# Kernel optimization log

Measured on AMD Instinct MI355X. Metric: run time of the kernel, lower is better.

Reference implementation:

```python
"""Hybrid streaming-encoder residual block (DEPTH layers), chunk-causal.

Per layer (macaron layout, pre-RMSNorm, plain residual adds):
  h = h + 0.5 * SwiGLU_1(RMSNorm(h))
  h = h + W_out [ ChunkRelAttn(group A) || MultiScalePool(group B) ]   (parallel head groups,
        both fed by ONE combined input projection of RMSNorm(h))
  h = h + CrossAttn(RMSNorm(h), RMSNorm(mem))                          (4 heads, 256 memory tokens)
  h = h + 0.5 * SwiGLU_2(RMSNorm(h))
final RMSNorm.

Inputs:  x (BATCH, SEQ, D_MODEL) float32, mem (BATCH, 256, D_MODEL) float32, plus weights.
Output:  (BATCH, SEQ, D_MODEL).
"""
import jax, jax.numpy as jnp
from jax import lax

D_MODEL = 2048
BATCH = 16
SEQ = 2048
DEPTH = 1

CHUNK = 64
LEFT_CHUNKS = 8
BAND = (LEFT_CHUNKS + 1) * CHUNK

D_MIX = D_MODEL
D_ATTN = D_MIX // 2
ATTN_HEADS = 16
ATTN_HEAD_DIM = D_ATTN // ATTN_HEADS
REL_CLIP = 128
D_POOL = D_MIX - D_ATTN
POOL_WINDOWS = (2, 4, 8, 16)
N_POOL_GROUPS = len(POOL_WINDOWS)
POOL_GROUP_DIM = D_POOL // N_POOL_GROUPS
D_IN = 3 * D_ATTN + D_POOL

N_MEM = 256
CROSS_HEADS = 4
CROSS_HEAD_DIM = 128
D_CROSS = CROSS_HEADS * CROSS_HEAD_DIM

D_FF = ((8 * D_MODEL // 3) + 255) // 256 * 256
FFN_RES_WEIGHT = 0.5
EPS = 1e-6
NEG_INF = -1e30


def rmsnorm(x, g):
    xf = x.astype(jnp.float32)
    y = xf * lax.rsqrt(jnp.mean(xf * xf, axis=-1, keepdims=True) + EPS)
    return (y * g.astype(jnp.float32)).astype(x.dtype)


def swiglu(x, w_gate, w_up, w_down):
    return (jax.nn.silu(x @ w_gate) * (x @ w_up)) @ w_down


def chunk_rel_attention(q, k, v, rel_table):
    """q,k,v: (B, S, H, Dh). Each chunk of CHUNK queries attends to its own chunk and
    the LEFT_CHUNKS previous chunks (a BAND-long key band), plus a per-head learned bias
    indexed by the clipped relative distance (query pos - key pos)."""
    B, S, H, Dh = q.shape
    nc = S // CHUNK
    pad = LEFT_CHUNKS * CHUNK
    kp = jnp.pad(k, ((0, 0), (pad, 0), (0, 0), (0, 0)))
    vp = jnp.pad(v, ((0, 0), (pad, 0), (0, 0), (0, 0)))
    q_band = pad + jnp.arange(CHUNK)
    rel = q_band[:, None] - jnp.arange(BAND)[None, :]
    rel_idx = jnp.clip(rel, -REL_CLIP, REL_CLIP) + REL_CLIP
    bias = rel_table[:, rel_idx].astype(jnp.float32)
    scale = Dh ** -0.5
    qc = q.reshape(B, nc, CHUNK, H, Dh).transpose(1, 0, 2, 3, 4)

    def one_chunk(args):
        c, qb = args
        start = c * CHUNK
        kb = lax.dynamic_slice_in_dim(kp, start, BAND, axis=1)
        vb = lax.dynamic_slice_in_dim(vp, start, BAND, axis=1)
        s = jnp.einsum('bqhd,bkhd->bhqk', qb, kb).astype(jnp.float32) * scale + bias[None]
        valid = (start + jnp.arange(BAND)) >= pad
        s = jnp.where(valid[None, None, None, :], s, NEG_INF)
        p = jax.nn.softmax(s, axis=-1).astype(vb.dtype)
        return jnp.einsum('bhqk,bkhd->bqhd', p, vb)

    out = lax.map(one_chunk, (jnp.arange(nc), qc))
    return out.transpose(1, 0, 2, 3, 4).reshape(B, S, H * Dh)


def multiscale_pool(u, w_pool, pool_scale):
    """u: (B, S, D_POOL) split into N_POOL_GROUPS channel groups; group g takes the
    trailing mean over POOL_WINDOWS[g] frames (cumulative-sum form, fewer frames at the
    start) minus the frame itself, then a per-group linear map and per-channel scale."""
    B, S, _ = u.shape
    uf = u.astype(jnp.float32)
    cs = jnp.concatenate([jnp.zeros((B, 1, D_POOL), jnp.float32), jnp.cumsum(uf, axis=1)], axis=1)
    t = jnp.arange(S)
    diffs = []
    for g, w in enumerate(POOL_WINDOWS):
        lo = jnp.maximum(t + 1 - w, 0)
        count = (t + 1 - lo).astype(jnp.float32)
        csg = cs[..., g * POOL_GROUP_DIM:(g + 1) * POOL_GROUP_DIM]
        mean = (csg[:, 1:] - csg[:, lo]) / count[None, :, None]
        diffs.append(mean - uf[..., g * POOL_GROUP_DIM:(g + 1) * POOL_GROUP_DIM])
    d = jnp.stack(diffs, axis=2).astype(u.dtype)
    y = jnp.einsum('bsgc,gcd->bsgd', d, w_pool).reshape(B, S, D_POOL)
    return y * pool_scale


def memory_cross_attention(h, mem, w_cq, w_ckv, w_co):
    B, S, _ = h.shape
    q = (h @ w_cq).reshape(B, S, CROSS_HEADS, CROSS_HEAD_DIM)
    kv = mem @ w_ckv
    k = kv[..., :D_CROSS].reshape(B, N_MEM, CROSS_HEADS, CROSS_HEAD_DIM)
    v = kv[..., D_CROSS:].reshape(B, N_MEM, CROSS_HEADS, CROSS_HEAD_DIM)
    s = jnp.einsum('bshd,bmhd->bhsm', q, k).astype(jnp.float32) * (CROSS_HEAD_DIM ** -0.5)
    p = jax.nn.softmax(s, axis=-1).astype(v.dtype)
    o = jnp.einsum('bhsm,bmhd->bshd', p, v).reshape(B, S, D_CROSS)
    return o @ w_co


def setup_inputs(seed: int = 0) -> dict:
    key = jax.random.key(seed)
    ks = jax.random.split(key, 24)
    f32 = jnp.float32

    def w(k, shape, fan_in):
        return jax.random.normal(k, shape, f32) * (fan_in ** -0.5)

    def gain(k, shape):
        return 1.0 + 0.05 * jax.random.normal(k, shape, f32)

    L = DEPTH
    return {
        "x": jax.random.normal(ks[0], (BATCH, SEQ, D_MODEL), f32),
        "mem": jax.random.normal(ks[1], (BATCH, N_MEM, D_MODEL), f32),
        "ffn1_norm": gain(ks[2], (L, D_MODEL)),
        "ffn1_w_gate": w(ks[3], (L, D_MODEL, D_FF), D_MODEL),
        "ffn1_w_up": w(ks[4], (L, D_MODEL, D_FF), D_MODEL),
        "ffn1_w_down": w(ks[5], (L, D_FF, D_MODEL), D_FF),
        "mix_norm": gain(ks[6], (L, D_MODEL)),
        "w_in": w(ks[7], (L, D_MODEL, D_IN), D_MODEL),
        "rel_bias": 0.5 * jax.random.normal(ks[8], (L, ATTN_HEADS, 2 * REL_CLIP + 1), f32),
        "w_pool": w(ks[9], (L, N_POOL_GROUPS, POOL_GROUP_DIM, POOL_GROUP_DIM), POOL_GROUP_DIM),
        "pool_scale": gain(ks[10], (L, D_POOL)),
        "w_out": w(ks[11], (L, D_MIX, D_MODEL), D_MIX),
        "cross_norm": gain(ks[12], (L, D_MODEL)),
        "mem_norm": gain(ks[13], (L, D_MODEL)),
        "w_cq": w(ks[14], (L, D_MODEL, D_CROSS), D_MODEL),
        "w_ckv": w(ks[15], (L, D_MODEL, 2 * D_CROSS), D_MODEL),
        "w_co": w(ks[16], (L, D_CROSS, D_MODEL), D_CROSS),
        "ffn2_norm": gain(ks[17], (L, D_MODEL)),
        "ffn2_w_gate": w(ks[18], (L, D_MODEL, D_FF), D_MODEL),
        "ffn2_w_up": w(ks[19], (L, D_MODEL, D_FF), D_MODEL),
        "ffn2_w_down": w(ks[20], (L, D_FF, D_MODEL), D_FF),
        "final_norm": gain(ks[21], (D_MODEL,)),
    }


def reference(x, mem, ffn1_norm, ffn1_w_gate, ffn1_w_up, ffn1_w_down, mix_norm, w_in,
              rel_bias, w_pool, pool_scale, w_out, cross_norm, mem_norm, w_cq, w_ckv, w_co,
              ffn2_norm, ffn2_w_gate, ffn2_w_up, ffn2_w_down, final_norm):
    B, S, _ = x.shape
    h = x
    for l in range(DEPTH):
        h = h + FFN_RES_WEIGHT * swiglu(rmsnorm(h, ffn1_norm[l]), ffn1_w_gate[l], ffn1_w_up[l], ffn1_w_down[l])
        z = rmsnorm(h, mix_norm[l]) @ w_in[l]
        q = z[..., 0 * D_ATTN:1 * D_ATTN].reshape(B, S, ATTN_HEADS, ATTN_HEAD_DIM)
        k = z[..., 1 * D_ATTN:2 * D_ATTN].reshape(B, S, ATTN_HEADS, ATTN_HEAD_DIM)
        v = z[..., 2 * D_ATTN:3 * D_ATTN].reshape(B, S, ATTN_HEADS, ATTN_HEAD_DIM)
        u = z[..., 3 * D_ATTN:]
        y_attn = chunk_rel_attention(q, k, v, rel_bias[l])
        y_pool = multiscale_pool(u, w_pool[l], pool_scale[l])
        h = h + jnp.concatenate([y_attn, y_pool], axis=-1) @ w_out[l]
        h = h + memory_cross_attention(rmsnorm(h, cross_norm[l]), rmsnorm(mem, mem_norm[l]),
                                       w_cq[l], w_ckv[l], w_co[l])
        h = h + FFN_RES_WEIGHT * swiglu(rmsnorm(h, ffn2_norm[l]), ffn2_w_gate[l], ffn2_w_up[l], ffn2_w_down[l])
    return rmsnorm(h, final_norm)
```

## Files before the change

kernel.hip:

```cpp
#include <hip/hip_runtime.h>
#include <hip/hip_cooperative_groups.h>
#include <cstdio>
#include <cstdint>
namespace cg = cooperative_groups;

#define LAS __attribute__((address_space(3)))
typedef unsigned short bf16_t;
typedef short bf16x8 __attribute__((ext_vector_type(8)));
typedef float f32x4 __attribute__((ext_vector_type(4)));
typedef float f32x2 __attribute__((ext_vector_type(2)));
typedef unsigned u32x4 __attribute__((ext_vector_type(4)));
typedef unsigned u32x2 __attribute__((ext_vector_type(2)));

constexpr int BATCH = 16, SEQ = 2048, DM = 2048, MTOK = BATCH * SEQ;
constexpr int DFF = 5632, DIN = 4096, DATT = 1024, DPOOL = 1024, NMEM = 256, DCROSS = 512;
constexpr int NREL = 257;
constexpr float EPS = 1e-6f;
constexpr float LOG2E = 1.4426950408889634f;

constexpr size_t MiB = 1u << 20;
constexpr size_t WS_ROWSS = 0;
constexpr size_t WS_WGU1 = 1 * MiB, WS_WD1 = 45 * MiB, WS_WIN = 67 * MiB, WS_WP = 83 * MiB, WS_WOUT = 84 * MiB, WS_WCQ = 92 * MiB,
                 WS_WCKV = 94 * MiB, WS_WCO = 98 * MiB, WS_WGU2 = 100 * MiB, WS_WD2 = 144 * MiB;
constexpr size_t WS_HB = 166 * MiB;
constexpr size_t WS_ACT = 294 * MiB;
constexpr size_t WS_Z = 294 * MiB;
constexpr size_t WS_VT = 550 * MiB;
constexpr size_t WS_Y = 646 * MiB;
constexpr size_t WS_CQ = 646 * MiB, WS_CO = 678 * MiB;
constexpr size_t WS_DP = 774 * MiB;
constexpr size_t WS_MEMN = 838 * MiB;
constexpr size_t WS_KC = 854 * MiB;
constexpr size_t WS_VCT = 858 * MiB;
constexpr size_t WS_END = 862 * MiB;

constexpr int LDS_BYTES = 147456;

__device__ __forceinline__ unsigned cvt_pk_bf16(float lo, float hi) { unsigned r; asm volatile("v_cvt_pk_bf16_f32 %0, %1, %2" : "=v"(r) : "v"(lo), "v"(hi)); return r; }
__device__ __forceinline__ float bf_lo(unsigned w) { return __uint_as_float(w << 16); }
__device__ __forceinline__ float bf_hi(unsigned w) { return __uint_as_float(w & 0xffff0000u); }
__device__ __forceinline__ float wave_sum(float v) {
#pragma unroll
    for (int o = 1; o < 64; o <<= 1) v += __shfl_xor(v, o);
    return v;
}

namespace pg8 {
constexpr int BM = 256, BK = 64, HALF = 128, HTB = HALF * BK * 2, STAGE_BYTES = 8 * HTB, NXCD = 8, WGM = 8;
__host__ __device__ __forceinline__ int lds_byte(int r, int c) { const int st = (r >> 4) * 2 + (c >> 5), rr = r & 15, cc = c & 31, ob = rr * 64 + cc * 2; return st * 1024 + (ob ^ (((ob >> 9) & 1) << 5)); }
__host__ __device__ __forceinline__ void stage_rc(int b, int& R, int& C) { const int st = b / 1024, sb = b % 1024, swz = sb ^ (((sb >> 9) & 1) << 5); R = (st >> 1) * 16 + swz / 64; C = (st & 1) * 32 + (swz % 64) / 2; }
__host__ __device__ __forceinline__ int perm32(int rho) { const int n = rho >> 4, i = rho & 15; return 8 * (i >> 2) + 4 * n + (i & 3); }

struct Unit { int pm, pn; };
struct Gemm { const bf16_t* A; const bf16_t* Bt; int lda, ldb, K, a_pn_step; };

struct StaticOrder {
    int nM, nN, nwg, G, c;
    __device__ void init(int M, int N, int G_, int c_) { nM = M / BM; nN = N / BM; nwg = nM * nN; G = G_; c = c_; }
    __device__ bool next(int i, Unit& u) const {
        const long L = (long)i * G + c; if (L >= nwg) return false;
        int wgid = (int)L; { const int q = nwg / NXCD, r = nwg % NXCD, xcd = wgid % NXCD, off = wgid / NXCD; wgid = (xcd < r ? xcd * (q + 1) : r * (q + 1) + (xcd - r) * q) + off; }
        const int nig = WGM * nN, gid = wgid / nig, fm = gid * WGM, gsz = (nM - fm) < WGM ? (nM - fm) : WGM;
        u.pm = fm + ((wgid % nig) % gsz); u.pn = (wgid % nig) / gsz; return true;
    }
};

struct EpiBf {
    bf16_t* O; int ldc; int col_off; const float* rowss; const float* colscale; int t_lo, t_hi, t_rows, t_cols; bf16_t* VT;
    __device__ __forceinline__ void operator()(const f32x4 (&acc)[2][2][4][2], const Unit& u, int wr, int wc, int fr, int fq) const {
        const int row0 = u.pm * BM + wr * 64 + fr, cl = wc * 32 + 8 * fq;
        const bool tr = (u.pn >= t_lo) && (u.pn < t_hi);
        f32x4 cs[2][2];
#pragma unroll
        for (int bj = 0; bj < 2; ++bj)
#pragma unroll
            for (int n = 0; n < 2; ++n) cs[bj][n] = colscale ? *(const f32x4*)(colscale + u.pn * BM + bj * HALF + cl + 4 * n) : (f32x4){1.f, 1.f, 1.f, 1.f};
#pragma unroll
        for (int ai = 0; ai < 2; ++ai)
#pragma unroll
            for (int m = 0; m < 4; ++m) {
                const int row = row0 + ai * HALF + m * 16;
                const float rsc = rowss ? __builtin_amdgcn_rsqf(rowss[row] * (1.0f / DM) + EPS) : 1.0f;
#pragma unroll
                for (int bj = 0; bj < 2; ++bj) {
                    const f32x4 v0 = acc[ai][bj][m][0] * rsc * cs[bj][0], v1 = acc[ai][bj][m][1] * rsc * cs[bj][1];
                    u32x4 w; w.x = cvt_pk_bf16(v0[0], v0[1]); w.y = cvt_pk_bf16(v0[2], v0[3]); w.z = cvt_pk_bf16(v1[0], v1[1]); w.w = cvt_pk_bf16(v1[2], v1[3]);
                    if (!tr) { *(u32x4*)(O + (size_t)row * ldc + col_off + u.pn * BM + bj * HALF + cl) = w; }
                    else {
                        const int cv = (u.pn - t_lo) * BM + bj * HALF + cl, b = row / t_rows, s = row - b * t_rows;
                        bf16_t* p = VT + ((size_t)b * t_cols + cv) * t_rows + s;
                        p[0] = (bf16_t)(w.x & 0xffffu); p[(size_t)t_rows] = (bf16_t)(w.x >> 16); p[(size_t)2 * t_rows] = (bf16_t)(w.y & 0xffffu); p[(size_t)3 * t_rows] = (bf16_t)(w.y >> 16);
                        p[(size_t)4 * t_rows] = (bf16_t)(w.z & 0xffffu); p[(size_t)5 * t_rows] = (bf16_t)(w.z >> 16); p[(size_t)6 * t_rows] = (bf16_t)(w.w & 0xffffu); p[(size_t)7 * t_rows] = (bf16_t)(w.w >> 16);
                    }
                }
            }
    }
};
__device__ __forceinline__ float silu_mul(float g, float u) { return g * __builtin_amdgcn_rcpf(1.0f + __expf(-g)) * u; }
struct EpiSwiglu {
    bf16_t* O; int ldc; const float* rowss;
    __device__ __forceinline__ void operator()(const f32x4 (&acc)[2][2][4][2], const Unit& u, int wr, int wc, int fr, int fq) const {
        const int row0 = u.pm * BM + wr * 64 + fr, cl = wc * 32 + 8 * fq;
#pragma unroll
        for (int ai = 0; ai < 2; ++ai)
#pragma unroll
            for (int m = 0; m < 4; ++m) {
                const int row = row0 + ai * HALF + m * 16;
                const float rsc = __builtin_amdgcn_rsqf(rowss[row] * (1.0f / DM) + EPS);
                const f32x4 g0 = acc[ai][0][m][0] * rsc, g1 = acc[ai][0][m][1] * rsc, u0 = acc[ai][1][m][0] * rsc, u1 = acc[ai][1][m][1] * rsc;
                u32x4 w;
                w.x = cvt_pk_bf16(silu_mul(g0[0], u0[0]), silu_mul(g0[1], u0[1])); w.y = cvt_pk_bf16(silu_mul(g0[2], u0[2]), silu_mul(g0[3], u0[3]));
                w.z = cvt_pk_bf16(silu_mul(g1[0], u1[0]), silu_mul(g1[1], u1[1])); w.w = cvt_pk_bf16(silu_mul(g1[2], u1[2]), silu_mul(g1[3], u1[3]));
                *(u32x4*)(O + (size_t)row * ldc + u.pn * HALF + cl) = w;
            }
    }
};
struct EpiRes {
    const float* hin; float* hout; bf16_t* hb; float* rowss_out; float alpha;
    __device__ __forceinline__ void operator()(const f32x4 (&acc)[2][2][4][2], const Unit& u, int wr, int wc, int fr, int fq) const {
        const int row0 = u.pm * BM + wr * 64 + fr, cl = u.pn * BM + wc * 32 + 8 * fq;
#pragma unroll
        for (int ai = 0; ai < 2; ++ai)
#pragma unroll
            for (int m = 0; m < 4; ++m) {
                const int row = row0 + ai * HALF + m * 16; const size_t off = (size_t)row * DM + cl;
                float ss = 0.f;
#pragma unroll
                for (int bj = 0; bj < 2; ++bj) {
                    f32x4 h0 = *(const f32x4*)(hin + off + bj * HALF), h1 = *(const f32x4*)(hin + off + bj * HALF + 4);
                    h0 = h0 + acc[ai][bj][m][0] * alpha; h1 = h1 + acc[ai][bj][m][1] * alpha;
                    *(f32x4*)(hout + off + bj * HALF) = h0; *(f32x4*)(hout + off + bj * HALF + 4) = h1;
                    ss += (h0[0] * h0[0] + h0[1] * h0[1]) + (h0[2] * h0[2] + h0[3] * h0[3]) + (h1[0] * h1[0] + h1[1] * h1[1]) + (h1[2] * h1[2] + h1[3] * h1[3]);
                    if (hb) { u32x4 w; w.x = cvt_pk_bf16(h0[0], h0[1]); w.y = cvt_pk_bf16(h0[2], h0[3]); w.z = cvt_pk_bf16(h1[0], h1[1]); w.w = cvt_pk_bf16(h1[2], h1[3]); *(u32x4*)(hb + off + bj * HALF) = w; }
                }
                ss += __shfl_xor(ss, 16); ss += __shfl_xor(ss, 32);
                if (fq == 0) unsafeAtomicAdd(rowss_out + row, ss);
                asm volatile("" ::: "memory");
            }
    }
};

template <class Epi, bool ALIGN_EPI = true>
__device__ __forceinline__ void gemm_phase(LAS unsigned char* lds, const Gemm g, const StaticOrder& S, const Epi& E) {
    const int tid = threadIdx.x, wid = __builtin_amdgcn_readfirstlane(tid >> 6), lane = tid & 63, wr = wid >> 2, wc = wid & 3, fr = lane & 15, fq = lane >> 4;
    const int K = g.K, nt = K / BK;
    unsigned voffA[2], voffB[2];
#pragma unroll
    for (int i = 0; i < 2; ++i) { int R, C; stage_rc(tid * 16 + i * 8192, R, C); const int Rb = (R & ~31) + perm32(R & 31);
        voffA[i] = (unsigned)(R * g.lda + C) * 2u; voffB[i] = (unsigned)(Rb * g.ldb + C) * 2u; }
    const size_t kstep = (size_t)(BK * 2);
    const size_t hstepA = (size_t)HALF * g.lda * 2, hstepB = (size_t)HALF * g.ldb * 2;
    const size_t tstepA = 2 * hstepA, tstepB = 2 * hstepB;
    const unsigned ldsw = (unsigned)wid * 1024u;
    const int aoff = lds_byte(wr * 64 + fr, fq * 8), boff = lds_byte(wc * 32 + fr, fq * 8);
#define PG8_SA(b, h) (((b) * 2 + (h)) * HTB)
#define PG8_SB(b, h) ((4 + (b) * 2 + (h)) * HTB)
#define PG8_STAGE(bufoff, gbase, voff) do { _Pragma("unroll") for (int _i = 0; _i < 2; ++_i) \
        __builtin_amdgcn_global_load_lds((const unsigned*)((const char*)(gbase) + (voff)[_i]), (LAS unsigned*)(lds + (bufoff) + ldsw + _i * 8192), 16, 0, 0); } while (0)
#define PG8_LDA(dst, b, h) do { _Pragma("unroll") for (int m = 0; m < 4; ++m) _Pragma("unroll") for (int k = 0; k < 2; ++k) dst[m][k] = *(const LAS bf16x8*)(lds + PG8_SA(b, h) + aoff + m * 2048 + k * 1024); } while (0)
#define PG8_LDB(dst, b, h) do { _Pragma("unroll") for (int n = 0; n < 2; ++n) _Pragma("unroll") for (int k = 0; k < 2; ++k) dst[n][k] = *(const LAS bf16x8*)(lds + PG8_SB(b, h) + boff + n * 2048 + k * 1024); } while (0)
#define PG8_MMA(ai, bj, At, Bt) do { __builtin_amdgcn_s_setprio(1); _Pragma("unroll") for (int m = 0; m < 4; ++m) _Pragma("unroll") for (int n = 0; n < 2; ++n) _Pragma("unroll") for (int k = 0; k < 2; ++k) \
        acc[ai][bj][m][n] = __builtin_amdgcn_mfma_f32_16x16x32_bf16(Bt[n][k], At[m][k], acc[ai][bj][m][n], 0, 0, 0); __builtin_amdgcn_s_setprio(0); } while (0)
#define PG8_WAIT_V(n) asm volatile("s_waitcnt vmcnt(" #n ")" ::: "memory")
#define PG8_WAIT_L(n) asm volatile("s_waitcnt lgkmcnt(" #n ")" ::: "memory")
#define PG8_BAR __builtin_amdgcn_s_barrier()
#define PG8_SCHED __builtin_amdgcn_sched_barrier(0)
    Unit cur, nxt; int ui = 0;
    if (!S.next(0, cur)) return;
    f32x4 acc[2][2][4][2];
#pragma unroll
    for (int a = 0; a < 2; ++a)
#pragma unroll
        for (int b = 0; b < 2; ++b)
#pragma unroll
            for (int m = 0; m < 4; ++m)
#pragma unroll
                for (int n = 0; n < 2; ++n) acc[a][b][m][n] = (f32x4){0.f, 0.f, 0.f, 0.f};
    bf16x8 At[4][2], B0[2][2], B1[2][2];
    const char* cA = (const char*)g.A + (size_t)cur.pm * tstepA + (size_t)cur.pn * g.a_pn_step; const char* cB = (const char*)g.Bt + (size_t)cur.pn * tstepB;
    PG8_STAGE(PG8_SB(0, 0), cB, voffB); PG8_STAGE(PG8_SB(0, 1), cB + hstepB, voffB); PG8_STAGE(PG8_SA(0, 0), cA, voffA); PG8_STAGE(PG8_SA(0, 1), cA + hstepA, voffA);
    if (wr == 1) PG8_BAR;
    PG8_WAIT_V(2); PG8_BAR;
    PG8_STAGE(PG8_SB(1, 0), cB + kstep, voffB); PG8_STAGE(PG8_SA(1, 0), cA + kstep, voffA); PG8_STAGE(PG8_SB(1, 1), cB + hstepB + kstep, voffB);
    PG8_WAIT_V(6); PG8_BAR;
    for (;;) {
        const bool has_next = S.next(ui + 1, nxt);
        const char* nA = has_next ? (const char*)g.A + (size_t)nxt.pm * tstepA + (size_t)nxt.pn * g.a_pn_step : cA; const char* nB = has_next ? (const char*)g.Bt + (size_t)nxt.pn * tstepB : cB;
        for (int t = 0; t < nt; t += 2) {
            const bool last = (t == nt - 2);
            const char* a1 = cA + (size_t)(t + 1) * kstep;
            const char* a2 = last ? nA : cA + (size_t)(t + 2) * kstep; const char* b2 = last ? nB : cB + (size_t)(t + 2) * kstep;
            const char* a3 = a2 + kstep; const char* b3 = b2 + kstep;
            PG8_LDB(B0, 0, 0); PG8_LDB(B1, 0, 1); PG8_SCHED; PG8_LDA(At, 0, 0); PG8_STAGE(PG8_SA(1, 1), a1 + hstepA, voffA);
            PG8_WAIT_V(8); PG8_WAIT_L(0); PG8_BAR; PG8_MMA(0, 0, At, B0); PG8_MMA(0, 1, At, B1); PG8_BAR; PG8_SCHED;
            PG8_LDA(At, 0, 1); PG8_STAGE(PG8_SB(0, 0), b2, voffB); PG8_STAGE(PG8_SB(0, 1), b2 + hstepB, voffB); PG8_STAGE(PG8_SA(0, 0), a2, voffA);
            PG8_WAIT_V(8); PG8_WAIT_L(0); PG8_BAR; PG8_MMA(1, 0, At, B0); PG8_MMA(1, 1, At, B1); PG8_BAR; PG8_SCHED;
            PG8_LDB(B0, 1, 0); PG8_LDB(B1, 1, 1); PG8_SCHED; PG8_LDA(At, 1, 0); PG8_STAGE(PG8_SA(0, 1), a2 + hstepA, voffA);
            PG8_WAIT_V(8); PG8_WAIT_L(0); PG8_BAR; PG8_MMA(0, 0, At, B0); PG8_MMA(0, 1, At, B1); PG8_BAR; PG8_SCHED;
            PG8_LDA(At, 1, 1); PG8_STAGE(PG8_SB(1, 0), b3, voffB); PG8_STAGE(PG8_SB(1, 1), b3 + hstepB, voffB); PG8_STAGE(PG8_SA(1, 0), a3, voffA);
            PG8_WAIT_V(8); PG8_WAIT_L(0); PG8_BAR; PG8_MMA(1, 0, At, B0); PG8_MMA(1, 1, At, B1); PG8_BAR; PG8_SCHED;
        }
        if constexpr (ALIGN_EPI) { if (wr == 0) PG8_BAR; }
        E(acc, cur, wr, wc, fr, fq);
        if (!has_next) break;
#pragma unroll
        for (int a = 0; a < 2; ++a)
#pragma unroll
            for (int b = 0; b < 2; ++b)
#pragma unroll
                for (int m = 0; m < 4; ++m)
#pragma unroll
                    for (int n = 0; n < 2; ++n) acc[a][b][m][n] = (f32x4){0.f, 0.f, 0.f, 0.f};
        cur = nxt; cA = nA; cB = nB; ++ui;
        if constexpr (ALIGN_EPI) { if (wr == 1) PG8_BAR; }
    }
    PG8_WAIT_V(0);
    if constexpr (!ALIGN_EPI) { if (wr == 0) PG8_BAR; }
    PG8_BAR;
#undef PG8_SA
#undef PG8_SB
#undef PG8_STAGE
#undef PG8_LDA
#undef PG8_LDB
#undef PG8_MMA
#undef PG8_WAIT_V
#undef PG8_WAIT_L
#undef PG8_BAR
#undef PG8_SCHED
}
}

template <int DH, bool BIAS, int NT, bool PF>
__device__ __forceinline__ void attn_wave32(const bf16_t* __restrict__ Qp, int ldq, const bf16_t* __restrict__ Kp, int ldk, const bf16_t* __restrict__ Vp, int ldv,
                                            bf16_t* __restrict__ Op, int ldo, int ntiles, float sc, const LAS float* tab, int rel_base, int lane) {
    constexpr int KS = DH / 32, DT = DH / 16;
    const int fr = lane & 15, fq = lane >> 4;
    bf16x8 qf[NT][KS];
#pragma unroll
    for (int nt = 0; nt < NT; ++nt)
#pragma unroll
        for (int ks = 0; ks < KS; ++ks) qf[nt][ks] = *(const bf16x8*)(Qp + (size_t)(nt * 16 + fr) * ldq + ks * 32 + fq * 8);
    f32x4 o[DT][NT];
#pragma unroll
    for (int dt = 0; dt < DT; ++dt)
#pragma unroll
        for (int nt = 0; nt < NT; ++nt) o[dt][nt] = (f32x4){0.f, 0.f, 0.f, 0.f};
    float mrun[NT], lrun[NT];
#pragma unroll
    for (int nt = 0; nt < NT; ++nt) { mrun[nt] = -1e30f; lrun[nt] = 0.f; }
    const bf16_t* kbase = Kp + (size_t)(8 * (fr >> 2) + (fr & 3)) * ldk + fq * 8;
    const bf16_t* vbase = Vp + (size_t)fr * ldv + fq * 8;
    bf16x8 kf[4][KS];
    if (PF) {
#pragma unroll
        for (int mt = 0; mt < 4; ++mt)
#pragma unroll
            for (int ks = 0; ks < KS; ++ks) kf[mt][ks] = *(const bf16x8*)(kbase + (size_t)((mt >> 1) * 32 + 4 * (mt & 1)) * ldk + ks * 32);
    }
#pragma nounroll
    for (int t = 0; t < ntiles; ++t) {
        bf16x8 vf[DT][2];
        if (PF) {
#pragma unroll
            for (int dt = 0; dt < DT; ++dt)
#pragma unroll
                for (int kb = 0; kb < 2; ++kb) vf[dt][kb] = *(const bf16x8*)(vbase + (size_t)(dt * 16) * ldv + t * 64 + kb * 32);
        } else {
#pragma unroll
            for (int mt = 0; mt < 4; ++mt)
#pragma unroll
                for (int ks = 0; ks < KS; ++ks) kf[mt][ks] = *(const bf16x8*)(kbase + (size_t)(t * 64 + (mt >> 1) * 32 + 4 * (mt & 1)) * ldk + ks * 32);
        }
        f32x4 s[4][NT];
#pragma unroll
        for (int mt = 0; mt < 4; ++mt)
#pragma unroll
            for (int nt = 0; nt < NT; ++nt) {
                s[mt][nt] = (f32x4){0.f, 0.f, 0.f, 0.f};
#pragma unroll
                for (int ks = 0; ks < KS; ++ks) s[mt][nt] = __builtin_amdgcn_mfma_f32_16x16x32_bf16(kf[mt][ks], qf[nt][ks], s[mt][nt], 0, 0, 0);
            }
        if (PF) {
            const int tn = (t + 1 < ntiles) ? t + 1 : t;
#pragma unroll
            for (int mt = 0; mt < 4; ++mt)
#pragma unroll
                for (int ks = 0; ks < KS; ++ks) kf[mt][ks] = *(const bf16x8*)(kbase + (size_t)(tn * 64 + (mt >> 1) * 32 + 4 * (mt & 1)) * ldk + ks * 32);
        }
        bf16x8 pf[NT][2];
        const int relt = rel_base - 64 * t;
        const bool cbias = BIAS && (relt - 63 >= 128);
#pragma unroll
        for (int nt = 0; nt < NT; ++nt) {
            float mloc = -1e30f;
#pragma unroll
            for (int mt = 0; mt < 4; ++mt)
#pragma unroll
                for (int j = 0; j < 4; ++j) {
                    float v = s[mt][nt][j] * sc;
                    if (BIAS) {
                        if (cbias) v += tab[256];
                        else { int rel = relt + (nt * 16 + fr) - ((mt >> 1) * 32 + 8 * fq + 4 * (mt & 1) + j); rel = rel < -128 ? -128 : (rel > 128 ? 128 : rel); v += tab[rel + 128]; }
                    }
                    s[mt][nt][j] = v; mloc = fmaxf(mloc, v);
                }
            mloc = fmaxf(mloc, __shfl_xor(mloc, 16)); mloc = fmaxf(mloc, __shfl_xor(mloc, 32));
            const float mnew = fmaxf(mrun[nt], mloc), alpha = __builtin_amdgcn_exp2f(mrun[nt] - mnew);
            mrun[nt] = mnew;
            float ls = 0.f;
#pragma unroll
            for (int mt = 0; mt < 4; ++mt)
#pragma unroll
                for (int j = 0; j < 4; ++j) { const float p = __builtin_amdgcn_exp2f(s[mt][nt][j] - mnew); s[mt][nt][j] = p; ls += p; }
            lrun[nt] = lrun[nt] * alpha + ls;
#pragma unroll
            for (int dt = 0; dt < DT; ++dt) o[dt][nt] = o[dt][nt] * alpha;
#pragma unroll
            for (int kb = 0; kb < 2; ++kb) {
                u32x4 w; w.x = cvt_pk_bf16(s[2 * kb][nt][0], s[2 * kb][nt][1]); w.y = cvt_pk_bf16(s[2 * kb][nt][2], s[2 * kb][nt][3]);
                w.z = cvt_pk_bf16(s[2 * kb + 1][nt][0], s[2 * kb + 1][nt][1]); w.w = cvt_pk_bf16(s[2 * kb + 1][nt][2], s[2 * kb + 1][nt][3]);
                pf[nt][kb] = __builtin_bit_cast(bf16x8, w);
            }
        }
        if (!PF) {
            asm volatile("" ::: "memory");
#pragma unroll
            for (int dt = 0; dt < DT; ++dt)
#pragma unroll
                for (int kb = 0; kb < 2; ++kb) vf[dt][kb] = *(const bf16x8*)(vbase + (size_t)(dt * 16) * ldv + t * 64 + kb * 32);
        }
#pragma unroll
        for (int dt = 0; dt < DT; ++dt)
#pragma unroll
            for (int nt = 0; nt < NT; ++nt)
#pragma unroll
                for (int kb = 0; kb < 2; ++kb) o[dt][nt] = __builtin_amdgcn_mfma_f32_16x16x32_bf16(vf[dt][kb], pf[nt][kb], o[dt][nt], 0, 0, 0);
    }
#pragma unroll
    for (int nt = 0; nt < NT; ++nt) {
        float l = lrun[nt]; l += __shfl_xor(l, 16); l += __shfl_xor(l, 32);
        const float inv = 1.0f / l;
#pragma unroll
        for (int dt = 0; dt < DT; ++dt) {
            const f32x4 v = o[dt][nt] * inv; u32x2 w; w.x = cvt_pk_bf16(v[0], v[1]); w.y = cvt_pk_bf16(v[2], v[3]);
            *(u32x2*)(Op + (size_t)(nt * 16 + fr) * ldo + dt * 16 + 4 * fq) = w;
        }
    }
}

struct Params {
    const float* x; const float* mem;
    const float* ffn1_norm; const float* ffn1_wg; const float* ffn1_wu; const float* ffn1_wd;
    const float* mix_norm; const float* w_in; const float* rel_bias; const float* w_pool; const float* pool_scale; const float* w_out;
    const float* cross_norm; const float* mem_norm; const float* w_cq; const float* w_ckv; const float* w_co;
    const float* ffn2_norm; const float* ffn2_wg; const float* ffn2_wu; const float* ffn2_wd; const float* final_norm;
    float* out; unsigned char* ws;
};

__device__ __forceinline__ void p0_transpose_item(const float* __restrict__ W, int K, int N, bf16_t* __restrict__ WT, int mode, int row_off, const float* __restrict__ gain, LAS float* scr, int item, int lane) {
    const int nblk = N / 32, kb = item / nblk, nb = item - kb * nblk, k0 = 64 * kb, n0 = 32 * nb;
#pragma unroll 8
    for (int i = 0; i < 32; ++i) { const int kk = 2 * i + (lane >> 5); const float gk = gain ? gain[k0 + kk] : 1.0f; scr[kk * 33 + (lane & 31)] = W[(size_t)(k0 + kk) * N + n0 + (lane & 31)] * gk; }
    asm volatile("s_waitcnt lgkmcnt(0)" ::: "memory");
    const int c = lane & 7;
    const int d0 = (mode == 0) ? (row_off + n0) : ((n0 >> 7) * 256 + (n0 & 127) + (mode == 2 ? 128 : 0));
#pragma unroll
    for (int j = 0; j < 4; ++j) { const int n = (lane >> 3) + 8 * j; const LAS float* s = scr + (8 * c) * 33 + n;
        u32x4 o; o.x = cvt_pk_bf16(s[0 * 33], s[1 * 33]); o.y = cvt_pk_bf16(s[2 * 33], s[3 * 33]); o.z = cvt_pk_bf16(s[4 * 33], s[5 * 33]); o.w = cvt_pk_bf16(s[6 * 33], s[7 * 33]);
        *(u32x4*)(WT + (size_t)(d0 + n) * K + k0 + 8 * c) = o; }
    asm volatile("s_waitcnt lgkmcnt(0)" ::: "memory");
}

__global__ void __launch_bounds__(512, 2) fwd_megakernel(Params P) {
    extern __shared__ __attribute__((aligned(16))) unsigned char lds_raw[];
    cg::grid_group grid = cg::this_grid();
    LAS unsigned char* lds = (LAS unsigned char*)lds_raw;
    const int tid = threadIdx.x, lane = tid & 63, wave = __builtin_amdgcn_readfirstlane(tid >> 6);
    const int G = gridDim.x, bx = blockIdx.x;
    const int gw = bx * 8 + wave, NGW = G * 8;
    unsigned char* ws = P.ws;
    float* rowss = (float*)(ws + WS_ROWSS);
    bf16_t* Wgu1 = (bf16_t*)(ws + WS_WGU1); bf16_t* Wd1 = (bf16_t*)(ws + WS_WD1); bf16_t* Win = (bf16_t*)(ws + WS_WIN); bf16_t* Wp = (bf16_t*)(ws + WS_WP);
    bf16_t* Wout = (bf16_t*)(ws + WS_WOUT); bf16_t* Wcq = (bf16_t*)(ws + WS_WCQ); bf16_t* Wckv = (bf16_t*)(ws + WS_WCKV); bf16_t* Wco = (bf16_t*)(ws + WS_WCO);
    bf16_t* Wgu2 = (bf16_t*)(ws + WS_WGU2); bf16_t* Wd2 = (bf16_t*)(ws + WS_WD2);
    bf16_t* HB = (bf16_t*)(ws + WS_HB); bf16_t* ACT = (bf16_t*)(ws + WS_ACT); bf16_t* Z = (bf16_t*)(ws + WS_Z); bf16_t* VT = (bf16_t*)(ws + WS_VT);
    bf16_t* Y = (bf16_t*)(ws + WS_Y); bf16_t* CQ = (bf16_t*)(ws + WS_CQ); bf16_t* CO = (bf16_t*)(ws + WS_CO); bf16_t* DP = (bf16_t*)(ws + WS_DP);
    bf16_t* MEMN = (bf16_t*)(ws + WS_MEMN); bf16_t* KC = (bf16_t*)(ws + WS_KC); bf16_t* VCT = (bf16_t*)(ws + WS_VCT);

#define RUN_GEMM(EPI, gM, gN, gdesc, edesc) do { pg8::StaticOrder S_; S_.init((gM), (gN), G, bx); pg8::gemm_phase<EPI>(lds, (gdesc), S_, (edesc)); } while (0)

    {
        LAS float* scr = (LAS float*)(lds + wave * 16384);
        constexpr int I_G = (DM / 64) * (DFF / 32), I_D = (DFF / 64) * (DM / 32), I_IN = (DM / 64) * (DIN / 32), I_P = (256 / 64) * (256 / 32), I_O = (DM / 64) * (DM / 32),
                      I_CQ = (DM / 64) * (DCROSS / 32), I_CKV = (DM / 64) * (2 * DCROSS / 32), I_CO = (DCROSS / 64) * (DM / 32);
        constexpr int NITEMS = 4 * I_G + 2 * I_D + I_IN + 4 * I_P + I_O + I_CQ + I_CKV + I_CO;
        for (int it = gw; it < NITEMS; it += NGW) {
            int r = it;
            if (r < I_G) { p0_transpose_item(P.ffn1_wg, DM, DFF, Wgu1, 1, 0, P.ffn1_norm, scr, r, lane); continue; } r -= I_G;
            if (r < I_G) { p0_transpose_item(P.ffn1_wu, DM, DFF, Wgu1, 2, 0, P.ffn1_norm, scr, r, lane); continue; } r -= I_G;
            if (r < I_D) { p0_transpose_item(P.ffn1_wd, DFF, DM, Wd1, 0, 0, nullptr, scr, r, lane); continue; } r -= I_D;
            if (r < I_G) { p0_transpose_item(P.ffn2_wg, DM, DFF, Wgu2, 1, 0, P.ffn2_norm, scr, r, lane); continue; } r -= I_G;
            if (r < I_G) { p0_transpose_item(P.ffn2_wu, DM, DFF, Wgu2, 2, 0, P.ffn2_norm, scr, r, lane); continue; } r -= I_G;
            if (r < I_D) { p0_transpose_item(P.ffn2_wd, DFF, DM, Wd2, 0, 0, nullptr, scr, r, lane); continue; } r -= I_D;
            if (r < I_IN) { p0_transpose_item(P.w_in, DM, DIN, Win, 0, 0, P.mix_norm, scr, r, lane); continue; } r -= I_IN;
            if (r < 4 * I_P) { const int gi = r / I_P; p0_transpose_item(P.w_pool + (size_t)gi * 65536, 256, 256, Wp, 0, gi * 256, nullptr, scr, r - gi * I_P, lane); continue; } r -= 4 * I_P;
            if (r < I_O) { p0_transpose_item(P.w_out, DM, DM, Wout, 0, 0, nullptr, scr, r, lane); continue; } r -= I_O;
            if (r < I_CQ) { p0_transpose_item(P.w_cq, DM, DCROSS, Wcq, 0, 0, P.cross_norm, scr, r, lane); continue; } r -= I_CQ;
            if (r < I_CKV) { p0_transpose_item(P.w_ckv, DM, 2 * DCROSS, Wckv, 0, 0, nullptr, scr, r, lane); continue; } r -= I_CKV;
            p0_transpose_item(P.w_co, DCROSS, DM, Wco, 0, 0, nullptr, scr, r, lane);
        }
        for (int i = bx * 512 + tid; i < 4 * MTOK; i += G * 512) rowss[MTOK + i] = 0.f;
        for (int m = gw; m < MTOK; m += NGW) {
            const f32x4* xr = (const f32x4*)(P.x + (size_t)m * DM) + lane; u32x2* o8 = (u32x2*)(HB + (size_t)m * DM) + lane; float s = 0.f;
#pragma unroll
            for (int j = 0; j < 8; ++j) { const f32x4 v = xr[64 * j]; s += (v[0] * v[0] + v[1] * v[1]) + (v[2] * v[2] + v[3] * v[3]); u32x2 w; w.x = cvt_pk_bf16(v[0], v[1]); w.y = cvt_pk_bf16(v[2], v[3]); o8[64 * j] = w; }
            s = wave_sum(s); if (lane == 0) rowss[m] = s;
        }
        for (int m = gw; m < BATCH * NMEM; m += NGW) {
            const f32x4* xr = (const f32x4*)(P.mem + (size_t)m * DM) + lane; const f32x4* gr = (const f32x4*)P.mem_norm + lane; u32x2* o8 = (u32x2*)(MEMN + (size_t)m * DM) + lane;
            f32x4 v[8]; float s = 0.f;
#pragma unroll
            for (int j = 0; j < 8; ++j) { v[j] = xr[64 * j]; s += (v[j][0] * v[j][0] + v[j][1] * v[j][1]) + (v[j][2] * v[j][2] + v[j][3] * v[j][3]); }
            const float rs = __builtin_amdgcn_rsqf(wave_sum(s) * (1.0f / DM) + EPS);
#pragma unroll
            for (int j = 0; j < 8; ++j) { const f32x4 gg = gr[64 * j]; const f32x4 y = v[j] * rs * gg; u32x2 w; w.x = cvt_pk_bf16(y[0], y[1]); w.y = cvt_pk_bf16(y[2], y[3]); o8[64 * j] = w; }
        }
    }
    grid.sync();
    RUN_GEMM(pg8::EpiSwiglu, MTOK, 2 * DFF, (pg8::Gemm{HB, Wgu1, DM, DM, DM, 0}), (pg8::EpiSwiglu{ACT, DFF, rowss}));
    RUN_GEMM(pg8::EpiBf, BATCH * NMEM, 2 * DCROSS, (pg8::Gemm{MEMN, Wckv, DM, DM, DM, 0}), (pg8::EpiBf{KC, DCROSS, 0, nullptr, nullptr, 2, 4, NMEM, DCROSS, VCT}));
    grid.sync();
    RUN_GEMM(pg8::EpiRes, MTOK, DM, (pg8::Gemm{ACT, Wd1, DFF, DFF, DFF, 0}), (pg8::EpiRes{P.x, P.out, HB, rowss + 1 * MTOK, 0.5f}));
    grid.sync();
    RUN_GEMM(pg8::EpiBf, MTOK, DIN, (pg8::Gemm{HB, Win, DM, DM, DM, 0}), (pg8::EpiBf{Z, DIN, 0, rowss + 1 * MTOK, nullptr, 8, 12, SEQ, DATT, VT}));
    grid.sync();
    {
        for (int task = gw; task < (MTOK / 64) * 4; task += NGW) {
            const int gi = task & 3, rt = task >> 2, sub = lane >> 5, cgi = lane & 31, w = 2 << gi;
            const int t0 = rt * 64 + sub * 32, tpos = t0 & (SEQ - 1);
            const bf16_t* up = Z + (size_t)t0 * DIN + 3 * DATT + gi * 256 + cgi * 8;
            bf16_t* dp = DP + (size_t)t0 * DPOOL + gi * 256 + cgi * 8;
            float sum[8];
#pragma unroll
            for (int e = 0; e < 8; ++e) sum[e] = 0.f;
            for (int i = 1; i < w; ++i) if (tpos - i >= 0) { const u32x4 v = *(const u32x4*)(up - (size_t)i * DIN);
                sum[0] += bf_lo(v.x); sum[1] += bf_hi(v.x); sum[2] += bf_lo(v.y); sum[3] += bf_hi(v.y); sum[4] += bf_lo(v.z); sum[5] += bf_hi(v.z); sum[6] += bf_lo(v.w); sum[7] += bf_hi(v.w); }
            for (int r = 0; r < 32; ++r) {
                const u32x4 v = *(const u32x4*)(up + (size_t)r * DIN);
                float cur[8] = {bf_lo(v.x), bf_hi(v.x), bf_lo(v.y), bf_hi(v.y), bf_lo(v.z), bf_hi(v.z), bf_lo(v.w), bf_hi(v.w)};
                const int have = tpos + r + 1; const float inv = 1.0f / (float)(have < w ? have : w);
                float d[8];
#pragma unroll
                for (int e = 0; e < 8; ++e) { sum[e] += cur[e]; d[e] = sum[e] * inv - cur[e]; }
                u32x4 o; o.x = cvt_pk_bf16(d[0], d[1]); o.y = cvt_pk_bf16(d[2], d[3]); o.z = cvt_pk_bf16(d[4], d[5]); o.w = cvt_pk_bf16(d[6], d[7]);
                *(u32x4*)(dp + (size_t)r * DPOOL) = o;
                if (have >= w) { const u32x4 q = *(const u32x4*)(up + (ptrdiff_t)(r - w + 1) * DIN);
                    sum[0] -= bf_lo(q.x); sum[1] -= bf_hi(q.x); sum[2] -= bf_lo(q.y); sum[3] -= bf_hi(q.y); sum[4] -= bf_lo(q.z); sum[5] -= bf_hi(q.z); sum[6] -= bf_lo(q.w); sum[7] -= bf_hi(q.w); }
            }
        }
        LAS float* tab = (LAS float*)lds;
        for (int bh = bx; bh < BATCH * 16; bh += G) {
            const int b = bh >> 4, h = bh & 15;
            __syncthreads();
            for (int i = tid; i < NREL; i += 512) tab[i] = P.rel_bias[h * NREL + i] * LOG2E;
            __syncthreads();
#pragma nounroll
            for (int i = 0; i < 8; ++i) {
                const int c = i * 4 + (wave >> 1), half = wave & 1, j0 = c < 8 ? 8 - c : 0, kstart = (c - 8 + j0) * 64;
                const size_t qrow = (size_t)b * SEQ + c * 64 + half * 32;
#ifndef NO_ATT5
                attn_wave32<64, true, 2, true>(Z + qrow * DIN + h * 64, DIN, Z + ((size_t)b * SEQ + kstart) * DIN + DATT + h * 64, DIN,
                                      VT + ((size_t)b * DATT + h * 64) * SEQ + kstart, SEQ, Y + qrow * DM + h * 64, DM, 9 - j0, 0.125f * LOG2E, tab, half * 32 + (8 - j0) * 64, lane);
#endif
            }
        }
        __syncthreads();
    }
    grid.sync();
    RUN_GEMM(pg8::EpiBf, MTOK, DPOOL, (pg8::Gemm{DP, Wp, DPOOL, 256, 256, 512}), (pg8::EpiBf{Y, DM, DATT, nullptr, P.pool_scale, 0, 0, 1, 1, nullptr}));
    grid.sync();
    RUN_GEMM(pg8::EpiRes, MTOK, DM, (pg8::Gemm{Y, Wout, DM, DM, DM, 0}), (pg8::EpiRes{P.out, P.out, HB, rowss + 2 * MTOK, 1.0f}));
    grid.sync();
    RUN_GEMM(pg8::EpiBf, MTOK, DCROSS, (pg8::Gemm{HB, Wcq, DM, DM, DM, 0}), (pg8::EpiBf{CQ, DCROSS, 0, rowss + 2 * MTOK, nullptr, 0, 0, 1, 1, nullptr}));
    grid.sync();
    {
        for (int it = bx; it < BATCH * 16; it += G) {
            const int b = it >> 4, sub = it & 15;
#pragma nounroll
            for (int r = 0; r < 4; ++r) {
                const int wu = r * 8 + wave, head = wu & 3, qblk = wu >> 2;
                const size_t qrow = (size_t)b * SEQ + sub * 128 + qblk * 16;
#ifndef NO_ATT9
                attn_wave32<128, false, 1, false>(CQ + qrow * DCROSS + head * 128, DCROSS, KC + (size_t)b * NMEM * DCROSS + head * 128, DCROSS,
                                        VCT + ((size_t)b * DCROSS + head * 128) * NMEM, NMEM, CO + qrow * DCROSS + head * 128, DCROSS, 4, 0.08838834764831845f * LOG2E, nullptr, 0, lane);
#endif
            }
        }
    }
    grid.sync();
    RUN_GEMM(pg8::EpiRes, MTOK, DM, (pg8::Gemm{CO, Wco, DCROSS, DCROSS, DCROSS, 0}), (pg8::EpiRes{P.out, P.out, HB, rowss + 3 * MTOK, 1.0f}));
    grid.sync();
    RUN_GEMM(pg8::EpiSwiglu, MTOK, 2 * DFF, (pg8::Gemm{HB, Wgu2, DM, DM, DM, 0}), (pg8::EpiSwiglu{ACT, DFF, rowss + 3 * MTOK}));
    grid.sync();
    RUN_GEMM(pg8::EpiRes, MTOK, DM, (pg8::Gemm{ACT, Wd2, DFF, DFF, DFF, 0}), (pg8::EpiRes{P.out, P.out, nullptr, rowss + 4 * MTOK, 0.5f}));
    grid.sync();
    {
        const float* rs4 = rowss + 4 * MTOK;
        for (int m = gw; m < MTOK; m += NGW) {
            f32x4* xr = (f32x4*)(P.out + (size_t)m * DM) + lane; const f32x4* gr = (const f32x4*)P.final_norm + lane;
            const float rs = __builtin_amdgcn_rsqf(rs4[m] * (1.0f / DM) + EPS);
#pragma unroll
            for (int j = 0; j < 8; ++j) { const f32x4 v = xr[64 * j]; xr[64 * j] = v * rs * gr[64 * j]; }
        }
    }
#undef RUN_GEMM
}

extern "C" void kernel_launch(void* const* d_in, const int* in_sizes, int n_in, void* d_out, int out_size, void* d_ws, size_t ws_size, hipStream_t stream) {
    static int grid_blocks = 0;
    if (grid_blocks == 0) {
        if (n_in != 22 || in_sizes[0] != MTOK * DM || out_size != MTOK * DM || ws_size < WS_END) {
            fprintf(stderr, "kernel_launch: unexpected shapes (n_in %d, in0 %d, out %d, ws %zu)\n", n_in, n_in > 0 ? in_sizes[0] : -1, out_size, ws_size); grid_blocks = -1; return; }
        int dev = 0, cus = 0, per_cu = 0;
        hipGetDevice(&dev);
        hipDeviceGetAttribute(&cus, hipDeviceAttributeMultiprocessorCount, dev);
        if (hipFuncSetAttribute((const void*)fwd_megakernel, hipFuncAttributeMaxDynamicSharedMemorySize, LDS_BYTES) != hipSuccess) { fprintf(stderr, "kernel_launch: hipFuncSetAttribute failed\n"); grid_blocks = -1; return; }
        if (hipOccupancyMaxActiveBlocksPerMultiprocessor(&per_cu, (const void*)fwd_megakernel, 512, LDS_BYTES) != hipSuccess || per_cu < 1) { fprintf(stderr, "kernel_launch: occupancy query gave %d\n", per_cu); per_cu = 1; }
        (void)hipGetLastError();
        grid_blocks = cus * per_cu;
    }
    if (grid_blocks < 0) return;
    Params p{};
    const float* const* in = (const float* const*)d_in;
    p.x = in[0]; p.mem = in[1]; p.ffn1_norm = in[2]; p.ffn1_wg = in[3]; p.ffn1_wu = in[4]; p.ffn1_wd = in[5]; p.mix_norm = in[6]; p.w_in = in[7]; p.rel_bias = in[8];
    p.w_pool = in[9]; p.pool_scale = in[10]; p.w_out = in[11]; p.cross_norm = in[12]; p.mem_norm = in[13]; p.w_cq = in[14]; p.w_ckv = in[15]; p.w_co = in[16];
    p.ffn2_norm = in[17]; p.ffn2_wg = in[18]; p.ffn2_wu = in[19]; p.ffn2_wd = in[20]; p.final_norm = in[21];
    p.out = (float*)d_out; p.ws = (unsigned char*)d_ws;
    void* args[] = {&p};
    hipError_t e = hipLaunchCooperativeKernel((const void*)fwd_megakernel, dim3(grid_blocks), dim3(512), args, LDS_BYTES, stream);
    if (e != hipSuccess) fprintf(stderr, "cooperative launch failed: %s (grid %d)\n", hipGetErrorString(e), grid_blocks);
}
```

Baseline: 6.048 ms.

## Keep residual stream in bf16, prefetch epilogue loads, double-buffer attention V, batch pooling loads

The residual epilogues stop reading and writing the fp32 residual stream. After the first FFN they read and write only the bf16 copy, with software-pipelined row loads, and the final norm reads that bf16 buffer. The change also preloads the row sum-of-squares values in the bf16 and SwiGLU epilogues, double-buffers V fragments in the attention inner loop, and batches the pooling loads eight rows at a time. Keeping the residual in bf16 cuts a large amount of fp32 traffic but rounds the residual to bf16 at every layer, which lowers precision. REP_* macros for repeat-timing experiments are also added; with the defaults each phase runs once.

```diff
diff --git a/kernel.hip b/kernel.hip
--- a/kernel.hip
+++ b/kernel.hip
@@ -34,6 +34,27 @@
 constexpr size_t WS_VCT = 858 * MiB;
 constexpr size_t WS_END = 862 * MiB;
 
+#ifndef REP_G1NULL
+#define REP_G1NULL 0
+#endif
+#ifndef REP_SYNC
+#define REP_SYNC 0
+#endif
+#ifndef REP_G2
+#define REP_G2 0
+#endif
+#ifndef REP_P0
+#define REP_P0 1
+#endif
+#ifndef REP_G1
+#define REP_G1 1
+#endif
+#ifndef REP_ATT
+#define REP_ATT 1
+#endif
+#ifndef REP_G3
+#define REP_G3 1
+#endif
 constexpr int LDS_BYTES = 147456;
 
 __device__ __forceinline__ unsigned cvt_pk_bf16(float lo, float hi) { unsigned r; asm volatile("v_cvt_pk_bf16_f32 %0, %1, %2" : "=v"(r) : "v"(lo), "v"(hi)); return r; }
@@ -70,17 +91,20 @@
     __device__ __forceinline__ void operator()(const f32x4 (&acc)[2][2][4][2], const Unit& u, int wr, int wc, int fr, int fq) const {
         const int row0 = u.pm * BM + wr * 64 + fr, cl = wc * 32 + 8 * fq;
         const bool tr = (u.pn >= t_lo) && (u.pn < t_hi);
-        f32x4 cs[2][2];
+        f32x4 cs[2][2]; float rsv[8];
 #pragma unroll
         for (int bj = 0; bj < 2; ++bj)
 #pragma unroll
             for (int n = 0; n < 2; ++n) cs[bj][n] = colscale ? *(const f32x4*)(colscale + u.pn * BM + bj * HALF + cl + 4 * n) : (f32x4){1.f, 1.f, 1.f, 1.f};
+#pragma unroll
+        for (int i = 0; i < 8; ++i) rsv[i] = rowss ? rowss[row0 + (i >> 2) * HALF + (i & 3) * 16] : 0.f;
+        asm volatile("" ::: "memory");
 #pragma unroll
         for (int ai = 0; ai < 2; ++ai)
 #pragma unroll
             for (int m = 0; m < 4; ++m) {
                 const int row = row0 + ai * HALF + m * 16;
-                const float rsc = rowss ? __builtin_amdgcn_rsqf(rowss[row] * (1.0f / DM) + EPS) : 1.0f;
+                const float rsc = rowss ? __builtin_amdgcn_rsqf(rsv[ai * 4 + m] * (1.0f / DM) + EPS) : 1.0f;
 #pragma unroll
                 for (int bj = 0; bj < 2; ++bj) {
                     const f32x4 v0 = acc[ai][bj][m][0] * rsc * cs[bj][0], v1 = acc[ai][bj][m][1] * rsc * cs[bj][1];
@@ -101,12 +125,16 @@
     bf16_t* O; int ldc; const float* rowss;
     __device__ __forceinline__ void operator()(const f32x4 (&acc)[2][2][4][2], const Unit& u, int wr, int wc, int fr, int fq) const {
         const int row0 = u.pm * BM + wr * 64 + fr, cl = wc * 32 + 8 * fq;
+        float rsv[8];
+#pragma unroll
+        for (int i = 0; i < 8; ++i) rsv[i] = rowss[row0 + (i >> 2) * HALF + (i & 3) * 16];
+        asm volatile("" ::: "memory");
 #pragma unroll
         for (int ai = 0; ai < 2; ++ai)
 #pragma unroll
             for (int m = 0; m < 4; ++m) {
                 const int row = row0 + ai * HALF + m * 16;
-                const float rsc = __builtin_amdgcn_rsqf(rowss[row] * (1.0f / DM) + EPS);
+                const float rsc = __builtin_amdgcn_rsqf(rsv[ai * 4 + m] * (1.0f / DM) + EPS);
                 const f32x4 g0 = acc[ai][0][m][0] * rsc, g1 = acc[ai][0][m][1] * rsc, u0 = acc[ai][1][m][0] * rsc, u1 = acc[ai][1][m][1] * rsc;
                 u32x4 w;
                 w.x = cvt_pk_bf16(silu_mul(g0[0], u0[0]), silu_mul(g0[1], u0[1])); w.y = cvt_pk_bf16(silu_mul(g0[2], u0[2]), silu_mul(g0[3], u0[3]));
@@ -115,34 +143,57 @@
             }
     }
 };
-struct EpiRes {
-    const float* hin; float* hout; bf16_t* hb; float* rowss_out; float alpha;
+template <bool F32IN> struct EpiRes {
+    const float* hin_f; bf16_t* hb; float* rowss_out; float alpha;
+    static constexpr int DEPTH = F32IN ? 2 : 4, NV = F32IN ? 4 : 2;
+    __device__ __forceinline__ void ld(f32x4 (&hv)[4], size_t off) const {
+        if (F32IN) { hv[0] = *(const f32x4*)(hin_f + off); hv[1] = *(const f32x4*)(hin_f + off + 4); hv[2] = *(const f32x4*)(hin_f + off + HALF); hv[3] = *(const f32x4*)(hin_f + off + HALF + 4); }
+        else { hv[0] = __builtin_bit_cast(f32x4, *(const u32x4*)(hb + off)); hv[1] = __builtin_bit_cast(f32x4, *(const u32x4*)(hb + off + HALF)); }
+    }
     __device__ __forceinline__ void operator()(const f32x4 (&acc)[2][2][4][2], const Unit& u, int wr, int wc, int fr, int fq) const {
         const int row0 = u.pm * BM + wr * 64 + fr, cl = u.pn * BM + wc * 32 + 8 * fq;
+        f32x4 hv[DEPTH][4];
+#pragma unroll
+        for (int gi = 0; gi < DEPTH; ++gi) ld(hv[gi], (size_t)(row0 + (gi >> 2) * HALF + (gi & 3) * 16) * DM + cl);
+#pragma unroll
+        for (int gi = 0; gi < 8; ++gi) {
+            const int ai = gi >> 2, m = gi & 3, cb = gi % DEPTH;
+            asm volatile("" ::: "memory");
+            const int row = row0 + ai * HALF + m * 16; const size_t off = (size_t)row * DM + cl;
+            float ss = 0.f;
+            u32x4 wv[2];
+#pragma unroll
+            for (int bj = 0; bj < 2; ++bj) {
+                f32x4 o0, o1;
+                if (F32IN) { o0 = hv[cb][2 * bj]; o1 = hv[cb][2 * bj + 1]; }
+                else { const u32x4 q = __builtin_bit_cast(u32x4, hv[cb][bj]); o0 = (f32x4){bf_lo(q.x), bf_hi(q.x), bf_lo(q.y), bf_hi(q.y)}; o1 = (f32x4){bf_lo(q.z), bf_hi(q.z), bf_lo(q.w), bf_hi(q.w)}; }
+                const f32x4 h0 = o0 + acc[ai][bj][m][0] * alpha, h1 = o1 + acc[ai][bj][m][1] * alpha;
+                ss += (h0[0] * h0[0] + h0[1] * h0[1]) + (h0[2] * h0[2] + h0[3] * h0[3]) + (h1[0] * h1[0] + h1[1] * h1[1]) + (h1[2] * h1[2] + h1[3] * h1[3]);
+                wv[bj].x = cvt_pk_bf16(h0[0], h0[1]); wv[bj].y = cvt_pk_bf16(h0[2], h0[3]); wv[bj].z = cvt_pk_bf16(h1[0], h1[1]); wv[bj].w = cvt_pk_bf16(h1[2], h1[3]);
+            }
+            if (gi + DEPTH < 8) ld(hv[cb], (size_t)(row0 + ((gi + DEPTH) >> 2) * HALF + ((gi + DEPTH) & 3) * 16) * DM + cl);
+            *(u32x4*)(hb + off) = wv[0]; *(u32x4*)(hb + off + HALF) = wv[1];
+            ss += __shfl_xor(ss, 16); ss += __shfl_xor(ss, 32);
+            if (rowss_out && fq == 0) unsafeAtomicAdd(rowss_out + row, ss);
+        }
+    }
+};
+
+struct EpiNull {
+    __device__ __forceinline__ void operator()(const f32x4 (&acc)[2][2][4][2], const Unit& u, int wr, int wc, int fr, int fq) const {
 #pragma unroll
         for (int ai = 0; ai < 2; ++ai)
 #pragma unroll
-            for (int m = 0; m < 4; ++m) {
-                const int row = row0 + ai * HALF + m * 16; const size_t off = (size_t)row * DM + cl;
-                float ss = 0.f;
-#pragma unroll
-                for (int bj = 0; bj < 2; ++bj) {
-                    f32x4 h0 = *(const f32x4*)(hin + off + bj * HALF), h1 = *(const f32x4*)(hin + off + bj * HALF + 4);
-                    h0 = h0 + acc[ai][bj][m][0] * alpha; h1 = h1 + acc[ai][bj][m][1] * alpha;
-                    *(f32x4*)(hout + off + bj * HALF) = h0; *(f32x4*)(hout + off + bj * HALF + 4) = h1;
-                    ss += (h0[0] * h0[0] + h0[1] * h0[1]) + (h0[2] * h0[2] + h0[3] * h0[3]) + (h1[0] * h1[0] + h1[1] * h1[1]) + (h1[2] * h1[2] + h1[3] * h1[3]);
-                    if (hb) { u32x4 w; w.x = cvt_pk_bf16(h0[0], h0[1]); w.y = cvt_pk_bf16(h0[2], h0[3]); w.z = cvt_pk_bf16(h1[0], h1[1]); w.w = cvt_pk_bf16(h1[2], h1[3]); *(u32x4*)(hb + off + bj * HALF) = w; }
-                }
-                ss += __shfl_xor(ss, 16); ss += __shfl_xor(ss, 32);
-                if (fq == 0) unsafeAtomicAdd(rowss_out + row, ss);
-                asm volatile("" ::: "memory");
-            }
+            for (int bj = 0; bj < 2; ++bj)
+#pragma unroll
+                for (int m = 0; m < 4; ++m) asm volatile("" :: "v"(acc[ai][bj][m][0]), "v"(acc[ai][bj][m][1]));
     }
 };
 
 template <class Epi, bool ALIGN_EPI = true>
 __device__ __forceinline__ void gemm_phase(LAS unsigned char* lds, const Gemm g, const StaticOrder& S, const Epi& E) {
-    const int tid = threadIdx.x, wid = __builtin_amdgcn_readfirstlane(tid >> 6), lane = tid & 63, wr = wid >> 2, wc = wid & 3, fr = lane & 15, fq = lane >> 4;
+    int tid_l = threadIdx.x; asm volatile("" : "+v"(tid_l));
+    const int tid = tid_l, wid = __builtin_amdgcn_readfirstlane(tid >> 6), lane = tid & 63, wr = wid >> 2, wc = wid & 3, fr = lane & 15, fq = lane >> 4;
     const int K = g.K, nt = K / BK;
     unsigned voffA[2], voffB[2];
 #pragma unroll
@@ -234,6 +285,7 @@
 __device__ __forceinline__ void attn_wave32(const bf16_t* __restrict__ Qp, int ldq, const bf16_t* __restrict__ Kp, int ldk, const bf16_t* __restrict__ Vp, int ldv,
                                             bf16_t* __restrict__ Op, int ldo, int ntiles, float sc, const LAS float* tab, int rel_base, int lane) {
     constexpr int KS = DH / 32, DT = DH / 16;
+    asm volatile("" : "+v"(lane));
     const int fr = lane & 15, fq = lane >> 4;
     bf16x8 qf[NT][KS];
 #pragma unroll
@@ -250,92 +302,56 @@
     for (int nt = 0; nt < NT; ++nt) { mrun[nt] = -1e30f; lrun[nt] = 0.f; }
     const bf16_t* kbase = Kp + (size_t)(8 * (fr >> 2) + (fr & 3)) * ldk + fq * 8;
     const bf16_t* vbase = Vp + (size_t)fr * ldv + fq * 8;
-    bf16x8 kf[4][KS];
-    if (PF) {
-#pragma unroll
-        for (int mt = 0; mt < 4; ++mt)
-#pragma unroll
-            for (int ks = 0; ks < KS; ++ks) kf[mt][ks] = *(const bf16x8*)(kbase + (size_t)((mt >> 1) * 32 + 4 * (mt & 1)) * ldk + ks * 32);
-    }
+    bf16x8 kf[4][KS], vfA[DT][2], vfB[DT][2];
+#define ATT_LOADK(tt) do { _Pragma("unroll") for (int mt = 0; mt < 4; ++mt) _Pragma("unroll") for (int ks = 0; ks < KS; ++ks) \
+        kf[mt][ks] = *(const bf16x8*)(kbase + (size_t)((tt) * 64 + (mt >> 1) * 32 + 4 * (mt & 1)) * ldk + ks * 32); } while (0)
+#define ATT_LOADV(dst, tt) do { _Pragma("unroll") for (int dt = 0; dt < DT; ++dt) _Pragma("unroll") for (int kb = 0; kb < 2; ++kb) \
+        dst[dt][kb] = *(const bf16x8*)(vbase + (size_t)(dt * 16) * ldv + (tt) * 64 + kb * 32); } while (0)
+#define ATT_BODY(t, vcur, vnext) do { \
+        const int tn_ = ((t) + 1 < ntiles) ? (t) + 1 : (t); \
+        if (PF) ATT_LOADV(vnext, tn_); else ATT_LOADK(t); \
+        f32x4 s[4][NT]; \
+        _Pragma("unroll") for (int mt = 0; mt < 4; ++mt) _Pragma("unroll") for (int nt = 0; nt < NT; ++nt) { s[mt][nt] = (f32x4){0.f, 0.f, 0.f, 0.f}; \
+            _Pragma("unroll") for (int ks = 0; ks < KS; ++ks) s[mt][nt] = __builtin_amdgcn_mfma_f32_16x16x32_bf16(kf[mt][ks], qf[nt][ks], s[mt][nt], 0, 0, 0); } \
+        if (PF) ATT_LOADK(tn_); \
+        bf16x8 pf[NT][2]; \
+        const int relt = rel_base - 64 * (t); \
+        const bool cbias = BIAS && (relt - 63 >= 128); \
+        _Pragma("unroll") for (int nt = 0; nt < NT; ++nt) { \
+            float mloc = -1e30f; \
+            _Pragma("unroll") for (int mt = 0; mt < 4; ++mt) _Pragma("unroll") for (int j = 0; j < 4; ++j) { \
+                float v = s[mt][nt][j] * sc; \
+                if (BIAS) { if (cbias) v += tab[256]; \
+                    else { int rel = relt + (nt * 16 + fr) - ((mt >> 1) * 32 + 8 * fq + 4 * (mt & 1) + j); rel = rel < -128 ? -128 : (rel > 128 ? 128 : rel); v += tab[rel + 128]; } } \
+                s[mt][nt][j] = v; mloc = fmaxf(mloc, v); } \
+            mloc = fmaxf(mloc, __shfl_xor(mloc, 16)); mloc = fmaxf(mloc, __shfl_xor(mloc, 32)); \
+            const float mnew = fmaxf(mrun[nt], mloc), alpha = __builtin_amdgcn_exp2f(mrun[nt] - mnew); \
+            mrun[nt] = mnew; \
+            float ls = 0.f; \
+            _Pragma("unroll") for (int mt = 0; mt < 4; ++mt) _Pragma("unroll") for (int j = 0; j < 4; ++j) { const float p = __builtin_amdgcn_exp2f(s[mt][nt][j] - mnew); s[mt][nt][j] = p; ls += p; } \
+            lrun[nt] = lrun[nt] * alpha + ls; \
+            _Pragma("unroll") for (int dt = 0; dt < DT; ++dt) o[dt][nt] = o[dt][nt] * alpha; \
+            _Pragma("unroll") for (int kb = 0; kb < 2; ++kb) { \
+                u32x4 w; w.x = cvt_pk_bf16(s[2 * kb][nt][0], s[2 * kb][nt][1]); w.y = cvt_pk_bf16(s[2 * kb][nt][2], s[2 * kb][nt][3]); \
+                w.z = cvt_pk_bf16(s[2 * kb + 1][nt][0], s[2 * kb + 1][nt][1]); w.w = cvt_pk_bf16(s[2 * kb + 1][nt][2], s[2 * kb + 1][nt][3]); \
+                pf[nt][kb] = __builtin_bit_cast(bf16x8, w); } } \
+        if (!PF) { asm volatile("" ::: "memory"); ATT_LOADV(vcur, t); } \
+        _Pragma("unroll") for (int dt = 0; dt < DT; ++dt) _Pragma("unroll") for (int nt = 0; nt < NT; ++nt) _Pragma("unroll") for (int kb = 0; kb < 2; ++kb) \
+            o[dt][nt] = __builtin_amdgcn_mfma_f32_16x16x32_bf16(vcur[dt][kb], pf[nt][kb], o[dt][nt], 0, 0, 0); \
+    } while (0)
+    if (PF) { ATT_LOADK(0); ATT_LOADV(vfA, 0);
 #pragma nounroll
-    for (int t = 0; t < ntiles; ++t) {
-        bf16x8 vf[DT][2];
-        if (PF) {
-#pragma unroll
-            for (int dt = 0; dt < DT; ++dt)
-#pragma unroll
-                for (int kb = 0; kb < 2; ++kb) vf[dt][kb] = *(const bf16x8*)(vbase + (size_t)(dt * 16) * ldv + t * 64 + kb * 32);
-        } else {
-#pragma unroll
-            for (int mt = 0; mt < 4; ++mt)
-#pragma unroll
-                for (int ks = 0; ks < KS; ++ks) kf[mt][ks] = *(const bf16x8*)(kbase + (size_t)(t * 64 + (mt >> 1) * 32 + 4 * (mt & 1)) * ldk + ks * 32);
-        }
-        f32x4 s[4][NT];
-#pragma unroll
-        for (int mt = 0; mt < 4; ++mt)
-#pragma unroll
-            for (int nt = 0; nt < NT; ++nt) {
-                s[mt][nt] = (f32x4){0.f, 0.f, 0.f, 0.f};
-#pragma unroll
-                for (int ks = 0; ks < KS; ++ks) s[mt][nt] = __builtin_amdgcn_mfma_f32_16x16x32_bf16(kf[mt][ks], qf[nt][ks], s[mt][nt], 0, 0, 0);
-            }
-        if (PF) {
-            const int tn = (t + 1 < ntiles) ? t + 1 : t;
-#pragma unroll
-            for (int mt = 0; mt < 4; ++mt)
-#pragma unroll
-                for (int ks = 0; ks < KS; ++ks) kf[mt][ks] = *(const bf16x8*)(kbase + (size_t)(tn * 64 + (mt >> 1) * 32 + 4 * (mt & 1)) * ldk + ks * 32);
-        }
-        bf16x8 pf[NT][2];
-        const int relt = rel_base - 64 * t;
-        const bool cbias = BIAS && (relt - 63 >= 128);
-#pragma unroll
-        for (int nt = 0; nt < NT; ++nt) {
-            float mloc = -1e30f;
-#pragma unroll
-            for (int mt = 0; mt < 4; ++mt)
-#pragma unroll
-                for (int j = 0; j < 4; ++j) {
-                    float v = s[mt][nt][j] * sc;
-                    if (BIAS) {
-                        if (cbias) v += tab[256];
-                        else { int rel = relt + (nt * 16 + fr) - ((mt >> 1) * 32 + 8 * fq + 4 * (mt & 1) + j); rel = rel < -128 ? -128 : (rel > 128 ? 128 : rel); v += tab[rel + 128]; }
-                    }
-                    s[mt][nt][j] = v; mloc = fmaxf(mloc, v);
-                }
-            mloc = fmaxf(mloc, __shfl_xor(mloc, 16)); mloc = fmaxf(mloc, __shfl_xor(mloc, 32));
-            const float mnew = fmaxf(mrun[nt], mloc), alpha = __builtin_amdgcn_exp2f(mrun[nt] - mnew);
-            mrun[nt] = mnew;
-            float ls = 0.f;
-#pragma unroll
-            for (int mt = 0; mt < 4; ++mt)
-#pragma unroll
-                for (int j = 0; j < 4; ++j) { const float p = __builtin_amdgcn_exp2f(s[mt][nt][j] - mnew); s[mt][nt][j] = p; ls += p; }
-            lrun[nt] = lrun[nt] * alpha + ls;
-#pragma unroll
-            for (int dt = 0; dt < DT; ++dt) o[dt][nt] = o[dt][nt] * alpha;
-#pragma unroll
-            for (int kb = 0; kb < 2; ++kb) {
-                u32x4 w; w.x = cvt_pk_bf16(s[2 * kb][nt][0], s[2 * kb][nt][1]); w.y = cvt_pk_bf16(s[2 * kb][nt][2], s[2 * kb][nt][3]);
-                w.z = cvt_pk_bf16(s[2 * kb + 1][nt][0], s[2 * kb + 1][nt][1]); w.w = cvt_pk_bf16(s[2 * kb + 1][nt][2], s[2 * kb + 1][nt][3]);
-                pf[nt][kb] = __builtin_bit_cast(bf16x8, w);
-            }
-        }
-        if (!PF) {
-            asm volatile("" ::: "memory");
-#pragma unroll
-            for (int dt = 0; dt < DT; ++dt)
-#pragma unroll
-                for (int kb = 0; kb < 2; ++kb) vf[dt][kb] = *(const bf16x8*)(vbase + (size_t)(dt * 16) * ldv + t * 64 + kb * 32);
-        }
-#pragma unroll
-        for (int dt = 0; dt < DT; ++dt)
-#pragma unroll
-            for (int nt = 0; nt < NT; ++nt)
-#pragma unroll
-                for (int kb = 0; kb < 2; ++kb) o[dt][nt] = __builtin_amdgcn_mfma_f32_16x16x32_bf16(vf[dt][kb], pf[nt][kb], o[dt][nt], 0, 0, 0);
-    }
+        for (int t = 0; t < ntiles; t += 2) {
+            ATT_BODY(t, vfA, vfB);
+            if (t + 1 < ntiles) ATT_BODY(t + 1, vfB, vfA);
+        }
+    } else {
+#pragma nounroll
+        for (int t = 0; t < ntiles; ++t) ATT_BODY(t, vfA, vfB);
+    }
+#undef ATT_BODY
+#undef ATT_LOADK
+#undef ATT_LOADV
 #pragma unroll
     for (int nt = 0; nt < NT; ++nt) {
         float l = lrun[nt]; l += __shfl_xor(l, 16); l += __shfl_xor(l, 32);
@@ -371,6 +387,28 @@
     asm volatile("s_waitcnt lgkmcnt(0)" ::: "memory");
 }
 
+#define rowss ((float*)(P.ws + WS_ROWSS))
+#define Wgu1 ((bf16_t*)(P.ws + WS_WGU1))
+#define Wd1 ((bf16_t*)(P.ws + WS_WD1))
+#define Win ((bf16_t*)(P.ws + WS_WIN))
+#define Wp ((bf16_t*)(P.ws + WS_WP))
+#define Wout ((bf16_t*)(P.ws + WS_WOUT))
+#define Wcq ((bf16_t*)(P.ws + WS_WCQ))
+#define Wckv ((bf16_t*)(P.ws + WS_WCKV))
+#define Wco ((bf16_t*)(P.ws + WS_WCO))
+#define Wgu2 ((bf16_t*)(P.ws + WS_WGU2))
+#define Wd2 ((bf16_t*)(P.ws + WS_WD2))
+#define HB ((bf16_t*)(P.ws + WS_HB))
+#define ACT ((bf16_t*)(P.ws + WS_ACT))
+#define Z ((bf16_t*)(P.ws + WS_Z))
+#define VT ((bf16_t*)(P.ws + WS_VT))
+#define Y ((bf16_t*)(P.ws + WS_Y))
+#define CQ ((bf16_t*)(P.ws + WS_CQ))
+#define CO ((bf16_t*)(P.ws + WS_CO))
+#define DP ((bf16_t*)(P.ws + WS_DP))
+#define MEMN ((bf16_t*)(P.ws + WS_MEMN))
+#define KC ((bf16_t*)(P.ws + WS_KC))
+#define VCT ((bf16_t*)(P.ws + WS_VCT))
 __global__ void __launch_bounds__(512, 2) fwd_megakernel(Params P) {
     extern __shared__ __attribute__((aligned(16))) unsigned char lds_raw[];
     cg::grid_group grid = cg::this_grid();
@@ -378,18 +416,9 @@
     const int tid = threadIdx.x, lane = tid & 63, wave = __builtin_amdgcn_readfirstlane(tid >> 6);
     const int G = gridDim.x, bx = blockIdx.x;
     const int gw = bx * 8 + wave, NGW = G * 8;
-    unsigned char* ws = P.ws;
-    float* rowss = (float*)(ws + WS_ROWSS);
-    bf16_t* Wgu1 = (bf16_t*)(ws + WS_WGU1); bf16_t* Wd1 = (bf16_t*)(ws + WS_WD1); bf16_t* Win = (bf16_t*)(ws + WS_WIN); bf16_t* Wp = (bf16_t*)(ws + WS_WP);
-    bf16_t* Wout = (bf16_t*)(ws + WS_WOUT); bf16_t* Wcq = (bf16_t*)(ws + WS_WCQ); bf16_t* Wckv = (bf16_t*)(ws + WS_WCKV); bf16_t* Wco = (bf16_t*)(ws + WS_WCO);
-    bf16_t* Wgu2 = (bf16_t*)(ws + WS_WGU2); bf16_t* Wd2 = (bf16_t*)(ws + WS_WD2);
-    bf16_t* HB = (bf16_t*)(ws + WS_HB); bf16_t* ACT = (bf16_t*)(ws + WS_ACT); bf16_t* Z = (bf16_t*)(ws + WS_Z); bf16_t* VT = (bf16_t*)(ws + WS_VT);
-    bf16_t* Y = (bf16_t*)(ws + WS_Y); bf16_t* CQ = (bf16_t*)(ws + WS_CQ); bf16_t* CO = (bf16_t*)(ws + WS_CO); bf16_t* DP = (bf16_t*)(ws + WS_DP);
-    bf16_t* MEMN = (bf16_t*)(ws + WS_MEMN); bf16_t* KC = (bf16_t*)(ws + WS_KC); bf16_t* VCT = (bf16_t*)(ws + WS_VCT);
-
 #define RUN_GEMM(EPI, gM, gN, gdesc, edesc) do { pg8::StaticOrder S_; S_.init((gM), (gN), G, bx); pg8::gemm_phase<EPI>(lds, (gdesc), S_, (edesc)); } while (0)
 
-    {
+    for (int rep_ = 0; rep_ < REP_P0; ++rep_) {
         LAS float* scr = (LAS float*)(lds + wave * 16384);
         constexpr int I_G = (DM / 64) * (DFF / 32), I_D = (DFF / 64) * (DM / 32), I_IN = (DM / 64) * (DIN / 32), I_P = (256 / 64) * (256 / 32), I_O = (DM / 64) * (DM / 32),
                       I_CQ = (DM / 64) * (DCROSS / 32), I_CKV = (DM / 64) * (2 * DCROSS / 32), I_CO = (DCROSS / 64) * (DM / 32);
@@ -427,14 +456,21 @@
         }
     }
     grid.sync();
+    for (int rep_ = 0; rep_ < REP_G1; ++rep_)
     RUN_GEMM(pg8::EpiSwiglu, MTOK, 2 * DFF, (pg8::Gemm{HB, Wgu1, DM, DM, DM, 0}), (pg8::EpiSwiglu{ACT, DFF, rowss}));
+    for (int rep_ = 0; rep_ < REP_G1NULL; ++rep_)
+    RUN_GEMM(pg8::EpiNull, MTOK, 2 * DFF, (pg8::Gemm{HB, Wgu1, DM, DM, DM, 0}), (pg8::EpiNull{}));
+    for (int rep_ = 0; rep_ < REP_SYNC; ++rep_) grid.sync();
     RUN_GEMM(pg8::EpiBf, BATCH * NMEM, 2 * DCROSS, (pg8::Gemm{MEMN, Wckv, DM, DM, DM, 0}), (pg8::EpiBf{KC, DCROSS, 0, nullptr, nullptr, 2, 4, NMEM, DCROSS, VCT}));
     grid.sync();
-    RUN_GEMM(pg8::EpiRes, MTOK, DM, (pg8::Gemm{ACT, Wd1, DFF, DFF, DFF, 0}), (pg8::EpiRes{P.x, P.out, HB, rowss + 1 * MTOK, 0.5f}));
-    grid.sync();
+    for (int rep_ = 0; rep_ < REP_G2; ++rep_)
+    RUN_GEMM(pg8::EpiRes<true>, MTOK, DM, (pg8::Gemm{ACT, Wd1, DFF, DFF, DFF, 0}), (pg8::EpiRes<true>{P.x, HB, nullptr, 0.5f}));
+    RUN_GEMM(pg8::EpiRes<true>, MTOK, DM, (pg8::Gemm{ACT, Wd1, DFF, DFF, DFF, 0}), (pg8::EpiRes<true>{P.x, HB, rowss + 1 * MTOK, 0.5f}));
+    grid.sync();
+    for (int rep_ = 0; rep_ < REP_G3; ++rep_)
     RUN_GEMM(pg8::EpiBf, MTOK, DIN, (pg8::Gemm{HB, Win, DM, DM, DM, 0}), (pg8::EpiBf{Z, DIN, 0, rowss + 1 * MTOK, nullptr, 8, 12, SEQ, DATT, VT}));
     grid.sync();
-    {
+    for (int rep_ = 0; rep_ < REP_ATT; ++rep_) {
         for (int task = gw; task < (MTOK / 64) * 4; task += NGW) {
             const int gi = task & 3, rt = task >> 2, sub = lane >> 5, cgi = lane & 31, w = 2 << gi;
             const int t0 = rt * 64 + sub * 32, tpos = t0 & (SEQ - 1);
@@ -445,17 +481,25 @@
             for (int e = 0; e < 8; ++e) sum[e] = 0.f;
             for (int i = 1; i < w; ++i) if (tpos - i >= 0) { const u32x4 v = *(const u32x4*)(up - (size_t)i * DIN);
                 sum[0] += bf_lo(v.x); sum[1] += bf_hi(v.x); sum[2] += bf_lo(v.y); sum[3] += bf_hi(v.y); sum[4] += bf_lo(v.z); sum[5] += bf_hi(v.z); sum[6] += bf_lo(v.w); sum[7] += bf_hi(v.w); }
-            for (int r = 0; r < 32; ++r) {
-                const u32x4 v = *(const u32x4*)(up + (size_t)r * DIN);
-                float cur[8] = {bf_lo(v.x), bf_hi(v.x), bf_lo(v.y), bf_hi(v.y), bf_lo(v.z), bf_hi(v.z), bf_lo(v.w), bf_hi(v.w)};
-                const int have = tpos + r + 1; const float inv = 1.0f / (float)(have < w ? have : w);
-                float d[8];
-#pragma unroll
-                for (int e = 0; e < 8; ++e) { sum[e] += cur[e]; d[e] = sum[e] * inv - cur[e]; }
-                u32x4 o; o.x = cvt_pk_bf16(d[0], d[1]); o.y = cvt_pk_bf16(d[2], d[3]); o.z = cvt_pk_bf16(d[4], d[5]); o.w = cvt_pk_bf16(d[6], d[7]);
-                *(u32x4*)(dp + (size_t)r * DPOOL) = o;
-                if (have >= w) { const u32x4 q = *(const u32x4*)(up + (ptrdiff_t)(r - w + 1) * DIN);
-                    sum[0] -= bf_lo(q.x); sum[1] -= bf_hi(q.x); sum[2] -= bf_lo(q.y); sum[3] -= bf_hi(q.y); sum[4] -= bf_lo(q.z); sum[5] -= bf_hi(q.z); sum[6] -= bf_lo(q.w); sum[7] -= bf_hi(q.w); }
+#pragma nounroll
+            for (int r0 = 0; r0 < 32; r0 += 8) {
+                u32x4 cv[8], ov[8];
+#pragma unroll
+                for (int j = 0; j < 8; ++j) cv[j] = *(const u32x4*)(up + (size_t)(r0 + j) * DIN);
+#pragma unroll
+                for (int j = 0; j < 8; ++j) { const int rr = r0 + j - w + 1; ov[j] = (tpos + rr >= 0) ? *(const u32x4*)(up + (ptrdiff_t)rr * DIN) : (u32x4){0u, 0u, 0u, 0u}; }
+#pragma unroll
+                for (int j = 0; j < 8; ++j) {
+                    const u32x4 v = cv[j], q = ov[j];
+                    const float cur[8] = {bf_lo(v.x), bf_hi(v.x), bf_lo(v.y), bf_hi(v.y), bf_lo(v.z), bf_hi(v.z), bf_lo(v.w), bf_hi(v.w)};
+                    const float old[8] = {bf_lo(q.x), bf_hi(q.x), bf_lo(q.y), bf_hi(q.y), bf_lo(q.z), bf_hi(q.z), bf_lo(q.w), bf_hi(q.w)};
+                    const int have = tpos + r0 + j + 1; const float inv = 1.0f / (float)(have < w ? have : w);
+                    float d[8];
+#pragma unroll
+                    for (int e = 0; e < 8; ++e) { sum[e] += cur[e]; d[e] = sum[e] * inv - cur[e]; sum[e] -= old[e]; }
+                    u32x4 o; o.x = cvt_pk_bf16(d[0], d[1]); o.y = cvt_pk_bf16(d[2], d[3]); o.z = cvt_pk_bf16(d[4], d[5]); o.w = cvt_pk_bf16(d[6], d[7]);
+                    *(u32x4*)(dp + (size_t)(r0 + j) * DPOOL) = o;
+                }
             }
         }
         LAS float* tab = (LAS float*)lds;
@@ -479,7 +523,7 @@
     grid.sync();
     RUN_GEMM(pg8::EpiBf, MTOK, DPOOL, (pg8::Gemm{DP, Wp, DPOOL, 256, 256, 512}), (pg8::EpiBf{Y, DM, DATT, nullptr, P.pool_scale, 0, 0, 1, 1, nullptr}));
     grid.sync();
-    RUN_GEMM(pg8::EpiRes, MTOK, DM, (pg8::Gemm{Y, Wout, DM, DM, DM, 0}), (pg8::EpiRes{P.out, P.out, HB, rowss + 2 * MTOK, 1.0f}));
+    RUN_GEMM(pg8::EpiRes<false>, MTOK, DM, (pg8::Gemm{Y, Wout, DM, DM, DM, 0}), (pg8::EpiRes<false>{nullptr, HB, rowss + 2 * MTOK, 1.0f}));
     grid.sync();
     RUN_GEMM(pg8::EpiBf, MTOK, DCROSS, (pg8::Gemm{HB, Wcq, DM, DM, DM, 0}), (pg8::EpiBf{CQ, DCROSS, 0, rowss + 2 * MTOK, nullptr, 0, 0, 1, 1, nullptr}));
     grid.sync();
@@ -498,19 +542,19 @@
         }
     }
     grid.sync();
-    RUN_GEMM(pg8::EpiRes, MTOK, DM, (pg8::Gemm{CO, Wco, DCROSS, DCROSS, DCROSS, 0}), (pg8::EpiRes{P.out, P.out, HB, rowss + 3 * MTOK, 1.0f}));
+    RUN_GEMM(pg8::EpiRes<false>, MTOK, DM, (pg8::Gemm{CO, Wco, DCROSS, DCROSS, DCROSS, 0}), (pg8::EpiRes<false>{nullptr, HB, rowss + 3 * MTOK, 1.0f}));
     grid.sync();
     RUN_GEMM(pg8::EpiSwiglu, MTOK, 2 * DFF, (pg8::Gemm{HB, Wgu2, DM, DM, DM, 0}), (pg8::EpiSwiglu{ACT, DFF, rowss + 3 * MTOK}));
     grid.sync();
-    RUN_GEMM(pg8::EpiRes, MTOK, DM, (pg8::Gemm{ACT, Wd2, DFF, DFF, DFF, 0}), (pg8::EpiRes{P.out, P.out, nullptr, rowss + 4 * MTOK, 0.5f}));
+    RUN_GEMM(pg8::EpiRes<false>, MTOK, DM, (pg8::Gemm{ACT, Wd2, DFF, DFF, DFF, 0}), (pg8::EpiRes<false>{nullptr, HB, rowss + 4 * MTOK, 0.5f}));
     grid.sync();
     {
         const float* rs4 = rowss + 4 * MTOK;
         for (int m = gw; m < MTOK; m += NGW) {
-            f32x4* xr = (f32x4*)(P.out + (size_t)m * DM) + lane; const f32x4* gr = (const f32x4*)P.final_norm + lane;
+            const u32x2* hr = (const u32x2*)(HB + (size_t)m * DM) + lane; f32x4* xr = (f32x4*)(P.out + (size_t)m * DM) + lane; const f32x4* gr = (const f32x4*)P.final_norm + lane;
             const float rs = __builtin_amdgcn_rsqf(rs4[m] * (1.0f / DM) + EPS);
 #pragma unroll
-            for (int j = 0; j < 8; ++j) { const f32x4 v = xr[64 * j]; xr[64 * j] = v * rs * gr[64 * j]; }
+            for (int j = 0; j < 8; ++j) { const u32x2 q = hr[64 * j]; const f32x4 v = (f32x4){bf_lo(q.x), bf_hi(q.x), bf_lo(q.y), bf_hi(q.y)}; xr[64 * j] = v * rs * gr[64 * j]; }
         }
     }
 #undef RUN_GEMM
```

Result: faster. 5.752 ms (-4.9%).
